# Performance work log

Measured on AMD Instinct MI355X. Metric: run time of the kernel, lower is better.

Reference implementation:

```python
"""Hybrid chunk-causal streaming-encoder trunk: 4 interleaved residual layers.

Layer i uses token mixer (i mod 2): 0 -> multi-scale retention (RetNet, chunkwise
recurrent form, chunk = 64), 1 -> stick-breaking attention (strictly causal, no
softmax, no positional encoding, 128-query blocks). Every layer is
  x = x + Mixer(RMSNorm(x));  x = x + SwiGLU(RMSNorm(x)).

Inputs:
  x            (BATCH, SEQ, D_MODEL)
  mix_norm     (DEPTH, D_MODEL)          pre-mixer RMSNorm gains
  ffn_norm     (DEPTH, D_MODEL)          pre-FFN RMSNorm gains
  ret_w_in     (N_RET, D_MODEL, 6144)    combined q|k|v|gate projection
  ret_out_norm (N_RET, RET_HEADS, RET_V_DIM) per-head output RMSNorm gains
  ret_w_o      (N_RET, 2048, D_MODEL)
  sb_w_in      (N_SB, D_MODEL, 3*D_MODEL) combined q|k|v projection
  sb_q_norm    (N_SB, SB_HEAD_DIM)       QK-norm gains
  sb_k_norm    (N_SB, SB_HEAD_DIM)
  sb_w_o       (N_SB, D_MODEL, D_MODEL)
  ffn_w_in     (DEPTH, D_MODEL, 2*FFN_HIDDEN) combined gate|up
  ffn_w_out    (DEPTH, FFN_HIDDEN, D_MODEL)
Output: (BATCH, SEQ, D_MODEL)
"""
import jax, jax.numpy as jnp
from jax import lax

D_MODEL = 1024
BATCH = 16
SEQ = 2048
DEPTH = 4

CHUNK = 64
N_MIXERS = 2
RET_HEADS = 4
RET_QK_DIM = 256
RET_V_DIM = 512
RET_IN = 2 * RET_HEADS * RET_QK_DIM + 2 * RET_HEADS * RET_V_DIM
SB_HEADS = 16
SB_HEAD_DIM = D_MODEL // SB_HEADS
SB_QBLOCK = 128
FFN_HIDDEN = -(-(8 * D_MODEL) // (3 * 256)) * 256
ROPE_THETA = 10000.0
EPS = 1e-6
N_RET = (DEPTH + 1) // 2
N_SB = DEPTH // 2


def rms_norm(x, gain):
    xf = x.astype(jnp.float32)
    y = xf * lax.rsqrt(jnp.mean(xf * xf, axis=-1, keepdims=True) + EPS)
    return (y * gain.astype(jnp.float32)).astype(x.dtype)


def rotary(x, positions):
    d = x.shape[-1]
    inv_freq = 1.0 / (ROPE_THETA ** (jnp.arange(0, d // 2, dtype=jnp.float32) / (d // 2)))
    ang = positions.astype(jnp.float32)[:, None] * inv_freq[None, :]
    cos = jnp.cos(ang)[None, :, None, :].astype(x.dtype)
    sin = jnp.sin(ang)[None, :, None, :].astype(x.dtype)
    x1, x2 = x[..., : d // 2], x[..., d // 2:]
    return jnp.concatenate([x1 * cos - x2 * sin, x1 * sin + x2 * cos], axis=-1)


def retention(h, w_in, out_gain, w_o):
    """Multi-scale retention, chunkwise recurrent, chunk-causal (whole own chunk visible)."""
    B, S, _ = h.shape
    H, DK, DV, C = RET_HEADS, RET_QK_DIM, RET_V_DIM, CHUNK
    N = S // C
    proj = h @ w_in
    q, k, v, g = jnp.split(proj, [H * DK, 2 * H * DK, 2 * H * DK + H * DV], axis=-1)
    pos = jnp.arange(S)
    q = rotary(q.reshape(B, S, H, DK), pos)
    k = rotary(k.reshape(B, S, H, DK), pos) * (DK ** -0.5)
    v = v.reshape(B, S, H, DV)
    to_chunks = lambda t: t.reshape(B, N, C, H, t.shape[-1]).transpose(1, 0, 3, 2, 4)
    qc, kc, vc = to_chunks(q), to_chunks(k), to_chunks(v)

    log_gamma = jnp.log(1.0 - 2.0 ** (-5.0 - jnp.arange(H, dtype=jnp.float32)))
    idx = jnp.arange(C, dtype=jnp.float32)
    intra = jnp.exp(log_gamma[:, None, None] * jnp.abs(idx[:, None] - idx[None, :])).astype(q.dtype)
    q_decay = jnp.exp(log_gamma[:, None] * (idx + 1.0)).astype(q.dtype)
    k_decay = jnp.exp(log_gamma[:, None] * (C - 1.0 - idx)).astype(q.dtype)
    chunk_decay = jnp.exp(log_gamma * C).astype(q.dtype)

    scores = jnp.einsum('nbhcd,nbhed->nbhce', qc, kc) * intra
    inner = jnp.einsum('nbhce,nbhev->nbhcv', scores, vc)

    def step(state, xs):
        qn, kn, vn = xs
        cross = jnp.einsum('bhcd,bhdv->bhcv', qn * q_decay[None, :, :, None], state)
        new_state = state * chunk_decay[None, :, None, None] + jnp.einsum(
            'bhcd,bhcv->bhdv', kn * k_decay[None, :, :, None], vn)
        return new_state, cross

    state0 = jnp.zeros((B, H, DK, DV), dtype=q.dtype)
    _, cross = lax.scan(step, state0, (qc, kc, vc))
    o = (inner + cross).transpose(1, 0, 3, 2, 4).reshape(B, S, H, DV)
    o = rms_norm(o, out_gain)
    o = o.reshape(B, S, H * DV) * jax.nn.silu(g)
    return o @ w_o


def stick_breaking(h, w_in, q_gain, k_gain, w_o):
    """Stick-breaking attention, strictly causal, swept in 128-query blocks."""
    B, S, _ = h.shape
    H, DH, QB = SB_HEADS, SB_HEAD_DIM, SB_QBLOCK
    q, k, v = jnp.split(h @ w_in, 3, axis=-1)
    heads = lambda t: t.reshape(B, S, H, DH).transpose(0, 2, 1, 3)
    q = rms_norm(heads(q), q_gain)
    k = rms_norm(heads(k), k_gain)
    v = heads(v)
    scale = DH ** -0.5
    outs = []
    for blk in range(S // QB):
        t0 = blk * QB
        kend = t0 + QB
        z = jnp.einsum('bhtd,bhsd->bhts', q[:, :, t0:kend], k[:, :, :kend]).astype(jnp.float32) * scale
        t_pos = t0 + jnp.arange(QB)
        s_pos = jnp.arange(kend)
        mask = s_pos[None, :] < t_pos[:, None]
        log_stay = jnp.where(mask, jax.nn.log_sigmoid(-z), 0.0)
        later = lax.cumsum(log_stay, axis=3, reverse=True) - log_stay
        weight = jnp.where(mask, jnp.exp(jax.nn.log_sigmoid(z) + later), 0.0)
        outs.append(jnp.einsum('bhts,bhsd->bhtd', weight.astype(v.dtype), v[:, :, :kend]))
    o = jnp.concatenate(outs, axis=2).transpose(0, 2, 1, 3).reshape(B, S, H * DH)
    return o @ w_o


def swiglu(h, w_in, w_out):
    gate, up = jnp.split(h @ w_in, 2, axis=-1)
    return (jax.nn.silu(gate) * up) @ w_out


def setup_inputs(seed: int = 0) -> dict:
    key = jax.random.key(seed)
    ks = jax.random.split(key, 12)
    nrm = lambda k, shape, fan_in: jax.random.normal(k, shape, jnp.float32) * (fan_in ** -0.5)
    gain = lambda k, shape: 1.0 + 0.02 * jax.random.normal(k, shape, jnp.float32)
    return {
        "x": jax.random.normal(ks[0], (BATCH, SEQ, D_MODEL), jnp.float32),
        "mix_norm": gain(ks[1], (DEPTH, D_MODEL)),
        "ffn_norm": gain(ks[2], (DEPTH, D_MODEL)),
        "ret_w_in": nrm(ks[3], (N_RET, D_MODEL, RET_IN), D_MODEL),
        "ret_out_norm": gain(ks[4], (N_RET, RET_HEADS, RET_V_DIM)),
        "ret_w_o": nrm(ks[5], (N_RET, RET_HEADS * RET_V_DIM, D_MODEL), RET_HEADS * RET_V_DIM),
        "sb_w_in": nrm(ks[6], (N_SB, D_MODEL, 3 * D_MODEL), D_MODEL),
        "sb_q_norm": gain(ks[7], (N_SB, SB_HEAD_DIM)),
        "sb_k_norm": gain(ks[8], (N_SB, SB_HEAD_DIM)),
        "sb_w_o": nrm(ks[9], (N_SB, D_MODEL, D_MODEL), D_MODEL),
        "ffn_w_in": nrm(ks[10], (DEPTH, D_MODEL, 2 * FFN_HIDDEN), D_MODEL),
        "ffn_w_out": nrm(ks[11], (DEPTH, FFN_HIDDEN, D_MODEL), FFN_HIDDEN),
    }


def reference(x, mix_norm, ffn_norm, ret_w_in, ret_out_norm, ret_w_o,
              sb_w_in, sb_q_norm, sb_k_norm, sb_w_o, ffn_w_in, ffn_w_out):
    for i in range(DEPTH):
        h = rms_norm(x, mix_norm[i])
        j = i // N_MIXERS
        if i % N_MIXERS == 0:
            x = x + retention(h, ret_w_in[j], ret_out_norm[j], ret_w_o[j])
        else:
            x = x + stick_breaking(h, sb_w_in[j], sb_q_norm[j], sb_k_norm[j], sb_w_o[j])
        x = x + swiglu(rms_norm(x, ffn_norm[i]), ffn_w_in[i], ffn_w_out[i])
    return x
```

## Files before the change

kernel.hip:

```cpp
#include <hip/hip_runtime.h>
#include <hip/hip_cooperative_groups.h>
#include <cstdio>
#include <cstdint>
namespace cg = cooperative_groups;
constexpr int MTOK = 32768, DM = 1024, SEQ = 2048, FFH = 2816;
constexpr float EPSN = 1e-6f;
constexpr float C2SB = 0.125f * 1.4426950408889634f;
__device__ __forceinline__ int opaque_tid() { int t = threadIdx.x; asm volatile("" : "+v"(t)); return t; }
namespace pg8 {
#define PG8_LAS __attribute__((address_space(3)))
typedef unsigned short bf16_t;
typedef short bf16x8 __attribute__((ext_vector_type(8)));
typedef float f32x4 __attribute__((ext_vector_type(4)));
typedef unsigned u32x4 __attribute__((ext_vector_type(4)));
constexpr int BM = 256, BK = 64, HALF = 128, HTB = HALF * BK * 2  , STAGE_BYTES = 8 * HTB, NXCD = 8, WGM = 8;

__host__ __device__ __forceinline__ int lds_byte(int r, int c) { const int st = (r >> 4) * 2 + (c >> 5), rr = r & 15, cc = c & 31, ob = rr * 64 + cc * 2; return st * 1024 + (ob ^ (((ob >> 9) & 1) << 5)); }
__host__ __device__ __forceinline__ void stage_rc(int b, int& R, int& C) { const int st = b / 1024, sb = b % 1024, swz = sb ^ (((sb >> 9) & 1) << 5); R = (st >> 1) * 16 + swz / 64; C = (st & 1) * 32 + (swz % 64) / 2; }
__host__ __device__ __forceinline__ int perm32(int rho) { const int n = rho >> 4, i = rho & 15; return 8 * (i >> 2) + 4 * n + (i & 3); }

struct Unit { int pm, pn; };
struct Gemm { const bf16_t* A; const bf16_t* Bt; int M, N, K; };

struct StaticOrder {
// ... 355 lines not shown
#define XB_SPIN_CAP (1u << 18)

__device__ __forceinline__ unsigned xb_ld(unsigned* p)              { return __hip_atomic_load(p, __ATOMIC_RELAXED, __HIP_MEMORY_SCOPE_AGENT); }
__device__ __forceinline__ unsigned xb_add(unsigned* p, unsigned v) { return __hip_atomic_fetch_add(p, v, __ATOMIC_RELAXED, __HIP_MEMORY_SCOPE_AGENT); }
__device__ __forceinline__ unsigned xb_xcc_id() { return (unsigned)__builtin_amdgcn_s_getreg((3 << 11) | 20) & 0xFu; }
#define XB_SPIN(cond, bar) do { unsigned _sp = 0; while (cond) { __builtin_amdgcn_s_sleep(1); \
    if ((++_sp & 255u) == 0u) { if (xb_ld(&(bar)[XB_TMO])) break; if (_sp > XB_SPIN_CAP) { atomicAdd(&(bar)[XB_TMO], 1u); break; } } } } while (0)

struct XcdBarrier {
    unsigned* bar; unsigned x;
    volatile LAS unsigned* st;
};

__device__ __forceinline__ XcdBarrier xcd_barrier_post(unsigned* bar, volatile LAS unsigned* st) {
    XcdBarrier b; b.bar = bar; b.x = xb_xcc_id(); b.st = st;
    if (threadIdx.x == 0) (void)xb_add(&bar[XB_XCNT(b.x)], 1u);
    return b;
}
__device__ __forceinline__ void xcd_barrier_complete(unsigned* bar, unsigned x, unsigned& nloc, unsigned& nx) {
    const unsigned G = gridDim.x * gridDim.y * gridDim.z;
    unsigned sum, cnt, mine, sp = 0u;
    for (;;) {
        sum = 0u; cnt = 0u; mine = 0u;
#pragma unroll
        for (unsigned j = 0; j < 16; ++j) { const unsigned c = xb_ld(&bar[XB_XCNT(j)]); sum += c; cnt += (c > 0u) ? 1u : 0u; mine = (j == x) ? c : mine; }
        if (sum == G) break;
        __builtin_amdgcn_s_sleep(1);
        if ((++sp & 255u) == 0u) { if (xb_ld(&bar[XB_TMO])) break; if (sp > XB_SPIN_CAP) { atomicAdd(&bar[XB_TMO], 1u); break; } }
    }
    nloc = mine > 0u ? mine : 1u; nx = cnt > 0u ? cnt : 1u;
}

__device__ __forceinline__ void xcd_barrier(const XcdBarrier& b) {
    asm volatile("s_waitcnt vmcnt(0)" ::: "memory");
    __syncthreads();
    if (threadIdx.x == 0) {
        unsigned* bar = b.bar;
        __builtin_amdgcn_s_waitcnt(0);
        unsigned nloc = b.st[0], nx = b.st[1];
        if (nloc == 0u) { xcd_barrier_complete(bar, b.x, nloc, nx); b.st[0] = nloc; b.st[1] = nx; }
        const unsigned old = xb_add(&bar[XB_XSUB(b.x)], 1u);
        const unsigned gen = old / nloc;
        if (old + 1u == (gen + 1u) * nloc) {
            __builtin_amdgcn_fence(__ATOMIC_RELEASE, "agent");
            asm volatile("s_waitcnt vmcnt(0)" ::: "memory");
            const unsigned og = xb_add(&bar[XB_TOP], 1u);
            const unsigned tg = og / nx;
            if (og + 1u == (tg + 1u) * nx) xb_add(&bar[XB_TOPGEN], 1u);
            else XB_SPIN(xb_ld(&bar[XB_TOPGEN]) == tg, bar);
            __builtin_amdgcn_fence(__ATOMIC_ACQUIRE, "agent");
            xb_add(&bar[XB_XGEN(b.x)], 1u);
            asm volatile("s_waitcnt vmcnt(0)" ::: "memory");
        } else {
            XB_SPIN(xb_ld(&bar[XB_XGEN(b.x)]) == gen, bar);
            __builtin_amdgcn_fence(__ATOMIC_ACQUIRE, "agent");
            asm volatile("s_waitcnt vmcnt(0)" ::: "memory");
        }
    }
    __syncthreads();
}

constexpr size_t MiB = 1u << 20;
constexpr size_t WS_SSQ = 0;
constexpr size_t WS_SSQP = 2 * MiB;
constexpr size_t WS_W = 4 * MiB;
constexpr size_t W_MI = 0, W_MO = 12 * MiB, W_FI = 16 * MiB, W_FO = 27 * MiB;
constexpr size_t WS_XB = 38 * MiB;
constexpr size_t WS_ACT = 102 * MiB;
constexpr size_t WS_BAR = 486 * MiB;
constexpr size_t WS_RSTD = 486 * MiB + 65536;
constexpr size_t WS_END = 486 * MiB + 65536 + 131072;
constexpr int LDS_BYTES = 147456;

__device__ __forceinline__ int dest_row(int mode, int c) {
    if (mode == 1) { const int pn = c >> 8, l = c & 255; return (pn << 8) + ((l >> 5) & 1) * 128 + (l >> 6) * 32 + (l & 31); }
    if (mode == 2) { const int half = c >= FFH ? 1 : 0; const int hc = c - half * FFH; return ((hc >> 7) << 8) + half * 128 + (hc & 127); }
    return c;
}
__device__ __forceinline__ void transpose_item(const float* W, int K, int N, const float* gain, bf16_t* WT, int mode, LAS float* scr, int item, int lane) {
    const int nblk = N / 64, kb = item / nblk, nb = item % nblk, k0 = 64 * kb, n0 = 64 * nb;
    const int lr = lane >> 4, c4 = (lane & 15) * 4;
#pragma unroll 8
    for (int i = 0; i < 16; ++i) { const int r = 4 * i + lr; const float gv = gain ? gain[k0 + r] : 1.0f;
        const f32x4 v = *(const f32x4*)(W + (size_t)(k0 + r) * N + n0 + c4);
        LAS float* d = scr + r * 65 + c4; d[0] = v[0] * gv; d[1] = v[1] * gv; d[2] = v[2] * gv; d[3] = v[3] * gv; }
    asm volatile("s_waitcnt lgkmcnt(0)" ::: "memory");
    const int c = lane & 7;
#pragma unroll
    for (int j = 0; j < 8; ++j) { const int n = (lane >> 3) + 8 * j; const LAS float* sp = scr + (8 * c) * 65 + n;
        u32x4 o; o.x = cvtpk(sp[0 * 65], sp[1 * 65]); o.y = cvtpk(sp[2 * 65], sp[3 * 65]); o.z = cvtpk(sp[4 * 65], sp[5 * 65]); o.w = cvtpk(sp[6 * 65], sp[7 * 65]);
        *(u32x4*)(WT + (size_t)dest_row(mode, n0 + n) * K + k0 + 8 * c) = o; }
    asm volatile("s_waitcnt lgkmcnt(0)" ::: "memory");
}
struct Args { const float* in[12]; float* out; unsigned char* ws; };
__device__ __forceinline__ void conv_weights(const Args& a, int i, LAS unsigned char* L) {
    const int tid = opaque_tid(), lane = tid & 63, wave = tid >> 6;
    LAS float* scr = (LAS float*)(L + wave * 16640);
    const int gw = blockIdx.x * 8 + wave, NGW = gridDim.x * 8;
    const int j = i >> 1; const bool ret = !(i & 1);
    bf16_t* wbase = (bf16_t*)(a.ws + WS_W);
    const int I_MI = ret ? 16 * 96 : 16 * 48, I_MO = ret ? 32 * 16 : 16 * 16, I_FI = 16 * 88, I_FO = 44 * 16;
    const int total = I_MI + I_MO + I_FI + I_FO;
    for (int it = gw; it < total; it += NGW) {
        int r = it;
        if (r < I_MI) { if (ret) transpose_item(a.in[3] + (size_t)j * 1024 * 6144, 1024, 6144, a.in[1] + i * 1024, wbase + W_MI / 2, 0, scr, r, lane);
                        else     transpose_item(a.in[6] + (size_t)j * 1024 * 3072, 1024, 3072, a.in[1] + i * 1024, wbase + W_MI / 2, 1, scr, r, lane);
                        continue; }
        r -= I_MI;
        if (r < I_MO) { if (ret) transpose_item(a.in[5] + (size_t)j * 2048 * 1024, 2048, 1024, a.in[4] + (size_t)j * 2048, wbase + W_MO / 2, 0, scr, r, lane);
                        else     transpose_item(a.in[9] + (size_t)j * 1024 * 1024, 1024, 1024, nullptr, wbase + W_MO / 2, 0, scr, r, lane);
                        continue; }
        r -= I_MO;
        if (r < I_FI) { transpose_item(a.in[10] + (size_t)i * 1024 * 5632, 1024, 5632, a.in[2] + i * 1024, wbase + W_FI / 2, 2, scr, r, lane); continue; }
        r -= I_FI;
        transpose_item(a.in[11] + (size_t)i * FFH * 1024, FFH, 1024, nullptr, wbase + W_FO / 2, 0, scr, r, lane);
    }
}
__device__ __forceinline__ void x_pass(const float* x, bf16_t* xb, float* rstd) {
    const int tid = opaque_tid(), lane = tid & 63, wave = tid >> 6;
    const int gw = blockIdx.x * 8 + wave, NGW = gridDim.x * 8;
#pragma unroll 2
    for (int m = gw; m < MTOK; m += NGW) {
        const f32x4* xr = (const f32x4*)(x + (size_t)m * DM) + lane;
        f32x4 v[4]; float s = 0.f;
#pragma unroll
        for (int jj = 0; jj < 4; ++jj) { v[jj] = xr[64 * jj]; s += (v[jj][0] * v[jj][0] + v[jj][1] * v[jj][1]) + (v[jj][2] * v[jj][2] + v[jj][3] * v[jj][3]); }
#pragma unroll
        for (int o = 1; o < 64; o <<= 1) s += __shfl_xor(s, o);
        u32x2* o8 = (u32x2*)(xb + (size_t)m * DM) + lane;
#pragma unroll
        for (int jj = 0; jj < 4; ++jj) { u32x2 w; w.x = cvtpk(v[jj][0], v[jj][1]); w.y = cvtpk(v[jj][2], v[jj][3]); o8[64 * jj] = w; }
        if (lane == 0) rstd[m] = rsqrtf(s * (1.0f / 1024.0f) + EPSN);
    }
}

__device__ __forceinline__ void rstd_pass(const float* ssq, float* rstd) {
    const int tid = opaque_tid();
    for (int row = blockIdx.x * 512 + tid; row < MTOK; row += gridDim.x * 512) {
        const f32x4* p = (const f32x4*)(ssq + (size_t)row * 16);
        const f32x4 a = p[0], b = p[1], c = p[2], d = p[3];
        const float s = ((a[0] + a[1]) + (a[2] + a[3])) + ((b[0] + b[1]) + (b[2] + b[3])) + ((c[0] + c[1]) + (c[2] + c[3])) + ((d[0] + d[1]) + (d[2] + d[3]));
        rstd[row] = rsqrtf(s * (1.0f / 1024.0f) + EPSN);
    }
}
constexpr int R_Q = 0, R_K = 34816, R_V = 71680, R_P = 92160, R_O = 101376;
__device__ __forceinline__ float bf2f(short x) { return __uint_as_float(((unsigned)(unsigned short)x) << 16); }
__device__ __forceinline__ void ret_phase(LAS unsigned char* L, const bf16_t* Qp, const bf16_t* Kp, bf16_t* Vp, const bf16_t* Gp, float* ssqp) {
    const int tid0 = opaque_tid(), w = __builtin_amdgcn_readfirstlane(tid0 >> 6);
#define RET_LANES() int tid = tid0; asm volatile("" : "+v"(tid)); const int lane = tid & 63, l15 = lane & 15, quad = lane >> 4, tq = l15 >> 2, tp = l15 & 3; (void)tq; (void)tp; (void)quad; (void)l15
    for (int uidx = blockIdx.x; uidx < 256; uidx += gridDim.x) {
        const int vcu = (uidx & 7) * 32 + (uidx >> 3);
        const int bh = vcu >> 2, vs = vcu & 3, b = bh >> 2, h = bh & 3;
        const float lg = __builtin_amdgcn_logf(1.0f - __builtin_amdgcn_exp2f(-5.0f - (float)h));
        const float ginv = __builtin_amdgcn_exp2f(-lg);
        f32x4 S[16];
#pragma unroll
        for (int k = 0; k < 16; ++k) S[k] = (f32x4){0.f, 0.f, 0.f, 0.f};
        const float cdec = __builtin_amdgcn_exp2f(lg * 64.0f);
        const size_t rowb = (size_t)b * SEQ;
        const int tid = tid0;
        const bf16_t* qsrc = Qp + (rowb + (tid >> 5)) * 1024 + h * 256 + (tid & 31) * 8;
        const bf16_t* ksrc = Kp + (rowb + (tid >> 5)) * 1024 + h * 256 + (tid & 31) * 8;
        bf16_t* vsrc = Vp + (rowb + (tid >> 4)) * 2048 + h * 512 + vs * 128 + (tid & 15) * 8;
        const bf16_t* gsrc = Gp + (rowb + (tid >> 4)) * 2048 + h * 512 + vs * 128 + (tid & 15) * 8;
        u32x4 rq[4], rk[4], rv[2], rg[2];
#pragma unroll
        for (int i = 0; i < 4; ++i) { rq[i] = *(const u32x4*)(qsrc + (size_t)i * 16 * 1024); rk[i] = *(const u32x4*)(ksrc + (size_t)i * 16 * 1024); }
#pragma unroll
        for (int i = 0; i < 2; ++i) rv[i] = *(const u32x4*)(vsrc + (size_t)i * 32 * 2048);
#pragma unroll 1
        for (int n = 0; n < 32; ++n) {
            const size_t row0 = rowb + n * 64;
            { RET_LANES();
#pragma unroll
            for (int i = 0; i < 4; ++i) { *(LAS u32x4*)(L + R_Q + ((tid >> 5) + 16 * i) * 544 + (tid & 31) * 16) = rq[i]; *(LAS u32x4*)(L + R_K + ((tid >> 5) + 16 * i) * 576 + (tid & 31) * 16) = rk[i]; }
#pragma unroll
            for (int i = 0; i < 2; ++i) *(LAS u32x4*)(L + R_V + ((tid >> 4) + 32 * i) * 320 + (tid & 15) * 16) = rv[i];
            }
            __syncthreads();
            if (n < 31) {
                const size_t adv = (size_t)(n + 1) * 64;
#pragma unroll
                for (int i = 0; i < 4; ++i) { rq[i] = *(const u32x4*)(qsrc + (adv + 16 * i) * 1024); rk[i] = *(const u32x4*)(ksrc + (adv + 16 * i) * 1024); }
#pragma unroll
                for (int i = 0; i < 2; ++i) rv[i] = *(const u32x4*)(vsrc + (adv + 32 * i) * 2048);
            }
            __builtin_amdgcn_sched_barrier(0);
            {
                RET_LANES();
                const int cb = w >> 1, eb0 = (w & 1) * 2;
                f32x4 sc0 = (f32x4){0.f, 0.f, 0.f, 0.f}, sc1 = sc0;
#pragma unroll
                for (int ks = 0; ks < 8; ++ks) {
                    const bf16x8 a = *(const LAS bf16x8*)(L + R_Q + (16 * cb + l15) * 544 + (32 * ks + 8 * quad) * 2);
                    const bf16x8 b0 = *(const LAS bf16x8*)(L + R_K + (16 * eb0 + l15) * 576 + (32 * ks + 8 * quad) * 2);
                    const bf16x8 b1 = *(const LAS bf16x8*)(L + R_K + (16 * (eb0 + 1) + l15) * 576 + (32 * ks + 8 * quad) * 2);
                    sc0 = MFMA16(b0, a, sc0); sc1 = MFMA16(b1, a, sc1);
                }
                const int c = 16 * cb + l15;
                float p0[4], p1[4];
#pragma unroll
                for (int i = 0; i < 4; ++i) { const int e0 = 16 * eb0 + 4 * quad + i, e1 = e0 + 16;
                    const float d0 = (float)(c > e0 ? c - e0 : e0 - c), d1 = (float)(c > e1 ? c - e1 : e1 - c);
                    p0[i] = sc0[i] * __builtin_amdgcn_exp2f(lg * d0); p1[i] = sc1[i] * __builtin_amdgcn_exp2f(lg * d1); }
                u32x2 w0, w1; w0.x = cvtpk(p0[0], p0[1]); w0.y = cvtpk(p0[2], p0[3]); w1.x = cvtpk(p1[0], p1[1]); w1.y = cvtpk(p1[2], p1[3]);
                *(LAS u32x2*)(L + R_P + c * 144 + (16 * eb0 + 4 * quad) * 2) = w0;
                *(LAS u32x2*)(L + R_P + c * 144 + (16 * (eb0 + 1) + 4 * quad) * 2) = w1;
            }
            __builtin_amdgcn_sched_barrier(0);
#pragma unroll
            for (int i = 0; i < 2; ++i) rg[i] = *(const u32x4*)(gsrc + ((size_t)n * 64 + 32 * i) * 2048);
            f32x4 oa[4]; bf16x8 bvs[2];
            { RET_LANES();
#pragma unroll
            for (int cb = 0; cb < 4; ++cb) oa[cb] = (f32x4){0.f, 0.f, 0.f, 0.f};
            {
                const LAS unsigned char* qb = L + R_Q + l15 * 544 + (8 * quad) * 2;
                bf16x8 qa[2][4];
#pragma unroll
                for (int cb = 0; cb < 4; ++cb) qa[0][cb] = *(const LAS bf16x8*)(qb + cb * 16 * 544);
#pragma unroll
                for (int ks = 0; ks < 8; ++ks) {
                    const int cu = ks & 1, nx = cu ^ 1;
                    if (ks < 7) {
#pragma unroll
                        for (int cb = 0; cb < 4; ++cb) qa[nx][cb] = *(const LAS bf16x8*)(qb + cb * 16 * 544 + (ks + 1) * 64);
                    }
                    __builtin_amdgcn_sched_barrier(0);
                    u32x4 bp; bp.x = cvtpk(S[2 * ks][0], S[2 * ks][1]); bp.y = cvtpk(S[2 * ks][2], S[2 * ks][3]); bp.z = cvtpk(S[2 * ks + 1][0], S[2 * ks + 1][1]); bp.w = cvtpk(S[2 * ks + 1][2], S[2 * ks + 1][3]);
                    const bf16x8 bst = __builtin_bit_cast(bf16x8, bp);
#pragma unroll
                    for (int cb = 0; cb < 4; ++cb) oa[cb] = MFMA16(bst, qa[cu][cb], oa[cb]);
                    __builtin_amdgcn_sched_barrier(0);
                }
            }
#pragma unroll
            for (int cb = 0; cb < 4; ++cb) oa[cb] = oa[cb] * __builtin_amdgcn_exp2f(lg * (float)(16 * cb + l15 + 1));
            }
            __builtin_amdgcn_sched_barrier(0);
            bf16x8 bvf[2];
            { RET_LANES();
#pragma unroll
            for (int ks = 0; ks < 2; ++ks) {
                const s16x4 vlo = trrd(L + R_V + (32 * ks + 8 * quad + tq) * 320 + (16 * w + 4 * tp) * 2);
                const s16x4 vhi = trrd(L + R_V + (32 * ks + 8 * quad + 4 + tq) * 320 + (16 * w + 4 * tp) * 2);
                bvf[ks] = cat8(vlo, vhi);
                float dj = __builtin_amdgcn_exp2f(lg * (float)(63 - 32 * ks - 8 * quad));
                float f[8] = {bf2f(vlo[0]), bf2f(vlo[1]), bf2f(vlo[2]), bf2f(vlo[3]), bf2f(vhi[0]), bf2f(vhi[1]), bf2f(vhi[2]), bf2f(vhi[3])};
#pragma unroll
                for (int q = 0; q < 8; ++q) { f[q] *= dj; dj *= ginv; }
                u32x4 sv; sv.x = cvtpk(f[0], f[1]); sv.y = cvtpk(f[2], f[3]); sv.z = cvtpk(f[4], f[5]); sv.w = cvtpk(f[6], f[7]);
                bvs[ks] = __builtin_bit_cast(bf16x8, sv);
            }
            }
            __builtin_amdgcn_sched_barrier(0);
            __builtin_amdgcn_sched_barrier(0);
            { RET_LANES();
#pragma unroll
            for (int k = 0; k < 16; ++k) S[k] = S[k] * cdec;
            {
                const LAS unsigned char* kb = L + R_K + (8 * quad + tq) * 576 + (8 * tp) * 2;
                s16x4 klo[2][4], khi[2][4];
#pragma unroll
                for (int kk = 0; kk < 4; ++kk) { klo[0][kk] = trrd((LAS unsigned char*)kb + (kk >> 1) * 64 + (kk & 1) * 8); khi[0][kk] = trrd((LAS unsigned char*)kb + 4 * 576 + (kk >> 1) * 64 + (kk & 1) * 8); }
#pragma unroll
                for (int g = 0; g < 8; ++g) {
                    const int cu = g & 1, nx = cu ^ 1;
                    if (g < 7) { const int ks1 = (g + 1) >> 2, k41 = (g + 1) & 3;
#pragma unroll
                        for (int kk = 0; kk < 4; ++kk) { klo[nx][kk] = trrd((LAS unsigned char*)kb + ks1 * 32 * 576 + ((4 * k41 + kk) >> 1) * 64 + (kk & 1) * 8); khi[nx][kk] = trrd((LAS unsigned char*)kb + ks1 * 32 * 576 + 4 * 576 + ((4 * k41 + kk) >> 1) * 64 + (kk & 1) * 8); }
                    }
                    __builtin_amdgcn_sched_barrier(0);
#pragma unroll
                    for (int kk = 0; kk < 4; ++kk) S[4 * (g & 3) + kk] = MFMA16(cat8(klo[cu][kk], khi[cu][kk]), bvs[g >> 2], S[4 * (g & 3) + kk]);
                    __builtin_amdgcn_sched_barrier(0);
                }
            }
            }
            __syncthreads();
            { RET_LANES();
#pragma unroll
            for (int ks = 0; ks < 2; ++ks) {
                bf16x8 pa[4];
#pragma unroll
                for (int cb = 0; cb < 4; ++cb) pa[cb] = *(const LAS bf16x8*)(L + R_P + (16 * cb + l15) * 144 + (32 * ks + 8 * quad) * 2);
#pragma unroll
                for (int cb = 0; cb < 4; ++cb) oa[cb] = MFMA16(bvf[ks], pa[cb], oa[cb]);
            }
#pragma unroll
            for (int cb = 0; cb < 4; ++cb) { u32x2 ow; ow.x = cvtpk(oa[cb][0], oa[cb][1]); ow.y = cvtpk(oa[cb][2], oa[cb][3]);
                *(LAS u32x2*)(L + R_O + (16 * cb + l15) * 272 + (16 * w + 4 * quad) * 2) = ow; }
            }
            __syncthreads();
            { RET_LANES();
#pragma unroll
            for (int i = 0; i < 2; ++i) {
                const int row = (tid >> 4) + 32 * i;
                const u32x4 o = *(const LAS u32x4*)(L + R_O + row * 272 + (tid & 15) * 16);
                const u32x4 g = rg[i];
                const float ov[8] = {bflo(o.x), bfhi(o.x), bflo(o.y), bfhi(o.y), bflo(o.z), bfhi(o.z), bflo(o.w), bfhi(o.w)};
                const float gv[8] = {bflo(g.x), bfhi(g.x), bflo(g.y), bfhi(g.y), bflo(g.z), bfhi(g.z), bflo(g.w), bfhi(g.w)};
                float ss = 0.f; float y[8];
#pragma unroll
                for (int q = 0; q < 8; ++q) { ss += ov[q] * ov[q]; y[q] = ov[q] * gv[q]; }
                u32x4 yv; yv.x = cvtpk(y[0], y[1]); yv.y = cvtpk(y[2], y[3]); yv.z = cvtpk(y[4], y[5]); yv.w = cvtpk(y[6], y[7]);
                *(u32x4*)(vsrc + ((size_t)n * 64 + 32 * i) * 2048) = yv;
                ss += __shfl_xor(ss, 1); ss += __shfl_xor(ss, 2); ss += __shfl_xor(ss, 4); ss += __shfl_xor(ss, 8);
                if ((tid & 15) == 0) ssqp[(row0 + row) * 16 + h * 4 + vs] = ss;
            }
            }
        }
        __syncthreads();
    }
}
#undef RET_LANES
constexpr int SB_KP = 144, SB_VP = 192, SB_KS = 64 * SB_KP, SB_VS = 64 * SB_VP, SB_VOFF = 6 * SB_KS, SB_FLAG = SB_VOFF + 6 * SB_VS;
constexpr float SB_STOP = 1.0995116e12f;
__device__ __forceinline__ void sb_tile(LAS unsigned char* Kb, LAS unsigned char* Vb, const bf16x8 (&qf)[4], f32x16& o0, f32x16& o1, float& carry,
                                        int kt, int q0, int qabs, int pir, int hf, int g1, int tq, int tp) {
    f32x16 s0, s1;
#pragma unroll
    for (int i = 0; i < 16; ++i) { s0[i] = 0.f; s1[i] = 0.f; }
#pragma unroll
    for (int ks = 0; ks < 4; ++ks) {
        const bf16x8 a0 = *(const LAS bf16x8*)(Kb + pir * SB_KP + (16 * ks + 8 * hf) * 2);
        const bf16x8 a1 = *(const LAS bf16x8*)(Kb + (pir + 16) * SB_KP + (16 * ks + 8 * hf) * 2);
        s0 = MFMA32(a0, qf[ks], s0); s1 = MFMA32(a1, qf[ks], s1);
    }
    const int kbase = 64 * kt + 32 * hf;
    if (64 * kt + 63 >= q0) {
#pragma unroll
        for (int i = 0; i < 16; ++i) { if (!(kbase + i < qabs)) s0[i] = -1e30f; if (!(kbase + 16 + i < qabs)) s1[i] = -1e30f; }
    }
    float dl = 1.0f;
#pragma unroll
    for (int i = 15; i >= 0; --i) { const float e = __builtin_amdgcn_exp2f(s1[i]); dl *= (1.0f + e); s1[i] = e * __builtin_amdgcn_rcpf(dl); }
#pragma unroll
    for (int i = 15; i >= 0; --i) { const float e = __builtin_amdgcn_exp2f(s0[i]); dl *= (1.0f + e); s0[i] = e * __builtin_amdgcn_rcpf(dl); }
    const float pdl = __shfl_xor(dl, 32);
    const float fac = __builtin_amdgcn_rcpf(carry * (hf == 0 ? pdl : 1.0f));
    carry = carry * dl * pdl;
#pragma unroll
    for (int mb = 0; mb < 2; ++mb)
#pragma unroll
        for (int s = 0; s < 2; ++s) {
            u32x4 pw;
            if (mb == 0) { pw.x = cvtpk(s0[8 * s + 0] * fac, s0[8 * s + 1] * fac); pw.y = cvtpk(s0[8 * s + 2] * fac, s0[8 * s + 3] * fac); pw.z = cvtpk(s0[8 * s + 4] * fac, s0[8 * s + 5] * fac); pw.w = cvtpk(s0[8 * s + 6] * fac, s0[8 * s + 7] * fac); }
            else         { pw.x = cvtpk(s1[8 * s + 0] * fac, s1[8 * s + 1] * fac); pw.y = cvtpk(s1[8 * s + 2] * fac, s1[8 * s + 3] * fac); pw.z = cvtpk(s1[8 * s + 4] * fac, s1[8 * s + 5] * fac); pw.w = cvtpk(s1[8 * s + 6] * fac, s1[8 * s + 7] * fac); }
            const bf16x8 pk = __builtin_bit_cast(bf16x8, pw);
            const int krow = 32 * hf + 16 * mb + 8 * s + tq;
            { const s16x4 vlo = trrd(Vb + krow * SB_VP + (16 * g1 + 4 * tp) * 2), vhi = trrd(Vb + (krow + 4) * SB_VP + (16 * g1 + 4 * tp) * 2);
              o0 = MFMA32(cat8(vlo, vhi), pk, o0); }
            { const s16x4 vlo = trrd(Vb + krow * SB_VP + (32 + 16 * g1 + 4 * tp) * 2), vhi = trrd(Vb + (krow + 4) * SB_VP + (32 + 16 * g1 + 4 * tp) * 2);
              o1 = MFMA32(cat8(vlo, vhi), pk, o1); }
        }
}
__device__ __forceinline__ void sb_phase(LAS unsigned char* L, const bf16_t* Qp, const bf16_t* Kp, const bf16_t* Vp, bf16_t* Op) {
    const int tid = opaque_tid(), lane = tid & 63, w = __builtin_amdgcn_readfirstlane(tid >> 6), n = lane & 31, hf = lane >> 5, g1 = (lane >> 4) & 1, tq = (lane & 15) >> 2, tp = lane & 3;
    const int pir = 32 * ((n >> 2) & 1) + (n & 3) + 4 * (n >> 3);
    const int sr = tid >> 3, sch = tid & 7;
    LAS unsigned* flags = (LAS unsigned*)(L + SB_FLAG);
    for (int bh = blockIdx.x; bh < 256; bh += gridDim.x) {
        const int b = bh >> 4, h = bh & 15;
        const size_t tb = (size_t)b * SEQ;
        const bf16_t* kcol = Kp + (tb + sr) * 1024 + h * 64 + sch * 8;
        const bf16_t* vcol = Vp + (tb + sr) * 1024 + h * 64 + sch * 8;
        u32x4 kreg[6], vreg[6]; bf16x8 qn[4];
#pragma unroll
        for (int ks = 0; ks < 4; ++ks) qn[ks] = *(const bf16x8*)(Qp + (tb + 256 * 7 + 32 * w + n) * 1024 + h * 64 + 16 * ks + 8 * hf);
        { const int lo = 4 * 7 - 2;
#pragma unroll
          for (int j = 0; j < 6; ++j) { kreg[j] = *(const u32x4*)(kcol + (size_t)(lo + j) * 64 * 1024); vreg[j] = *(const u32x4*)(vcol + (size_t)(lo + j) * 64 * 1024); } }
#pragma unroll 1
        for (int kq = 7; kq >= 0; --kq) {
            int lo = 4 * kq - 2; if (lo < 0) lo = 0;
            const int q0 = 256 * kq + 32 * w, qabs = q0 + n;
            bf16x8 qf[4];
#pragma unroll
            for (int ks = 0; ks < 4; ++ks) qf[ks] = qn[ks];
#pragma unroll
            for (int j = 0; j < 6; ++j) { *(LAS u32x4*)(L + j * SB_KS + sr * SB_KP + sch * 16) = kreg[j]; *(LAS u32x4*)(L + SB_VOFF + j * SB_VS + sr * SB_VP + sch * 16) = vreg[j]; }
            __syncthreads();
            if (kq > 0) { int nlo = 4 * (kq - 1) - 2; if (nlo < 0) nlo = 0; const int ncnt = 4 * (kq - 1) + 4 - nlo;
#pragma unroll
                for (int ks = 0; ks < 4; ++ks) qn[ks] = *(const bf16x8*)(Qp + (tb + 256 * (kq - 1) + 32 * w + n) * 1024 + h * 64 + 16 * ks + 8 * hf);
#pragma unroll
                for (int j = 0; j < 6; ++j) if (j < ncnt) { kreg[j] = *(const u32x4*)(kcol + (size_t)(nlo + j) * 64 * 1024); vreg[j] = *(const u32x4*)(vcol + (size_t)(nlo + j) * 64 * 1024); } }
            f32x16 o0, o1;
#pragma unroll
            for (int i = 0; i < 16; ++i) { o0[i] = 0.f; o1[i] = 0.f; }
            float carry = 1.0f;
            int kt = (q0 + 30) >> 6; bool done = false;
#pragma unroll 1
            for (; kt >= lo; --kt) {
                sb_tile(L + (kt - lo) * SB_KS, L + SB_VOFF + (kt - lo) * SB_VS, qf, o0, o1, carry, kt, q0, qabs, pir, hf, g1, tq, tp);
                if (__all(carry >= SB_STOP)) { done = true; break; }
            }
            bool need = !done && lo > 0;
            if (lane == 0) flags[w] = need ? 1u : 0u;
            __syncthreads();
            int flo = lo;
#pragma unroll 1
            for (;;) {
                unsigned any = 0;
#pragma unroll
                for (int q = 0; q < 8; ++q) any |= flags[q];
                if (!any) break;
                --flo;
                const u32x4 kx = *(const u32x4*)(kcol + (size_t)flo * 64 * 1024), vx = *(const u32x4*)(vcol + (size_t)flo * 64 * 1024);
                __syncthreads();
                *(LAS u32x4*)(L + sr * SB_KP + sch * 16) = kx; *(LAS u32x4*)(L + SB_VOFF + sr * SB_VP + sch * 16) = vx;
                __syncthreads();
                if (need) {
                    sb_tile(L, L + SB_VOFF, qf, o0, o1, carry, flo, q0, qabs, pir, hf, g1, tq, tp);
                    if (__all(carry >= SB_STOP) || flo == 0) need = false;
                }
                if (lane == 0) flags[w] = need ? 1u : 0u;
                __syncthreads();
            }
            bf16_t* orow = Op + (tb + qabs) * 1024 + h * 64;
#pragma unroll
            for (int g4 = 0; g4 < 4; ++g4) {
                u32x2 w0, w1; w0.x = cvtpk(o0[4 * g4], o0[4 * g4 + 1]); w0.y = cvtpk(o0[4 * g4 + 2], o0[4 * g4 + 3]); w1.x = cvtpk(o1[4 * g4], o1[4 * g4 + 1]); w1.y = cvtpk(o1[4 * g4 + 2], o1[4 * g4 + 3]);
                *(u32x2*)(orow + 8 * g4 + 4 * hf) = w0; *(u32x2*)(orow + 32 + 8 * g4 + 4 * hf) = w1;
            }
        }
        __syncthreads();
    }
}

__global__ void __launch_bounds__(512, 2) fwd_kernel(Args a) {
    extern __shared__ __attribute__((aligned(16))) unsigned char lds[];
    LAS unsigned char* L = (LAS unsigned char*)lds;
    cg::grid_group grid = cg::this_grid();
    const int G = gridDim.x, bx = blockIdx.x;
    { unsigned char* ws0 = a.ws; x_pass(a.in[0], (bf16_t*)(ws0 + WS_XB), (float*)(ws0 + WS_RSTD)); }
    conv_weights(a, 0, L);
    unsigned* barw = (unsigned*)(a.ws + WS_BAR);
    volatile LAS unsigned* bst = (volatile LAS unsigned*)(L + LDS_BYTES - 64);
    if (bx == 0) { for (int u = threadIdx.x; u < XCD_BAR_WORDS; u += 512) barw[u] = 0u; }
    if (threadIdx.x < 2) bst[threadIdx.x] = 0u;
    grid.sync();
    const XcdBarrier bar = xcd_barrier_post(barw, bst);
#define GSYNC() xcd_barrier(bar)
#pragma unroll 1
    for (int i = 0; i < 4; ++i) {
        const int j = i >> 1; const bool ret = !(i & 1);
        if (i > 0) { conv_weights(a, i, L); rstd_pass((const float*)(a.ws + WS_SSQ), (float*)(a.ws + WS_RSTD)); GSYNC(); }
        size_t zoff = 0; asm volatile("" : "+s"(zoff)); unsigned char* ws = a.ws + zoff;
        float* ssq = (float*)(ws + WS_SSQ); float* ssqp = (float*)(ws + WS_SSQP); float* rstd = (float*)(ws + WS_RSTD);
        bf16_t* wb = (bf16_t*)(ws + WS_W); bf16_t* xb = (bf16_t*)(ws + WS_XB); bf16_t* act = (bf16_t*)(ws + WS_ACT);
        bf16_t* W_mi = wb + W_MI / 2; bf16_t* W_mo = wb + W_MO / 2; bf16_t* W_fi = wb + W_FI / 2; bf16_t* W_fo = wb + W_FO / 2;
        const bf16_t* moA; int moK;
        if (ret) {
            { pg8::Gemm g{xb, W_mi, MTOK, 6144, 1024}; pg8::StaticOrder S; S.init(MTOK, 6144, G, bx);
              pg8::EpiRetProj E{act, rstd};
              pg8::gemm_phase<pg8::EpiRetProj, pg8::StaticOrder, true, true>(L, g, S, E); }
            GSYNC();
            ret_phase(L, act, act + (size_t)MTOK * 1024, act + (size_t)MTOK * 2048, act + (size_t)MTOK * 4096, ssqp);
            GSYNC();
            moA = act + (size_t)MTOK * 2048; moK = 2048;
        } else {
// ... 46 lines not shown
```

Measured before the change: 4.392 ms.

## Warp-specialize retention chunk loop into producer and state-update wave groups

The retention phase is split so waves 4-7 handle global loads of Q/K/V/gate, the intra-chunk QK^T decay scores, and the gated output/sum-of-squares epilogue. Waves 0-3 each own two 16-column V slices of the recurrent state and do the inter-chunk and intra-chunk output MFMAs plus the state update. The aim is to overlap memory traffic and score computation with the state-carrying MFMA chain across chunks. In exchange each state wave holds twice the accumulator registers, the load waves take on twice as many rows each, and the barrier choreography between the two groups becomes more intricate.

```diff
diff --git a/kernel.hip b/kernel.hip
--- a/kernel.hip
+++ b/kernel.hip
@@ -531,69 +531,95 @@
         const int vcu = (uidx & 7) * 32 + (uidx >> 3);
         const int bh = vcu >> 2, vs = vcu & 3, b = bh >> 2, h = bh & 3;
         const float lg = __builtin_amdgcn_logf(1.0f - __builtin_amdgcn_exp2f(-5.0f - (float)h));
-        const float ginv = __builtin_amdgcn_exp2f(-lg);
-        f32x4 S[16];
-#pragma unroll
-        for (int k = 0; k < 16; ++k) S[k] = (f32x4){0.f, 0.f, 0.f, 0.f};
-        const float cdec = __builtin_amdgcn_exp2f(lg * 64.0f);
         const size_t rowb = (size_t)b * SEQ;
-        const int tid = tid0;
-        const bf16_t* qsrc = Qp + (rowb + (tid >> 5)) * 1024 + h * 256 + (tid & 31) * 8;
-        const bf16_t* ksrc = Kp + (rowb + (tid >> 5)) * 1024 + h * 256 + (tid & 31) * 8;
-        bf16_t* vsrc = Vp + (rowb + (tid >> 4)) * 2048 + h * 512 + vs * 128 + (tid & 15) * 8;
-        const bf16_t* gsrc = Gp + (rowb + (tid >> 4)) * 2048 + h * 512 + vs * 128 + (tid & 15) * 8;
-        u32x4 rq[4], rk[4], rv[2], rg[2];
-#pragma unroll
-        for (int i = 0; i < 4; ++i) { rq[i] = *(const u32x4*)(qsrc + (size_t)i * 16 * 1024); rk[i] = *(const u32x4*)(ksrc + (size_t)i * 16 * 1024); }
-#pragma unroll
-        for (int i = 0; i < 2; ++i) rv[i] = *(const u32x4*)(vsrc + (size_t)i * 32 * 2048);
+        if (w >= 4) {
+            int ht = tid0 - 256; asm volatile("" : "+v"(ht));
+            const bf16_t* qsrc = Qp + (rowb + (ht >> 5)) * 1024 + h * 256 + (ht & 31) * 8;
+            const bf16_t* ksrc = Kp + (rowb + (ht >> 5)) * 1024 + h * 256 + (ht & 31) * 8;
+            bf16_t* vsrc = Vp + (rowb + (ht >> 4)) * 2048 + h * 512 + vs * 128 + (ht & 15) * 8;
+            const bf16_t* gsrc = Gp + (rowb + (ht >> 4)) * 2048 + h * 512 + vs * 128 + (ht & 15) * 8;
+            u32x4 rq[8], rk[8], rv[4], rg[4];
+#pragma unroll
+            for (int i = 0; i < 8; ++i) { rq[i] = *(const u32x4*)(qsrc + (size_t)i * 8 * 1024); rk[i] = *(const u32x4*)(ksrc + (size_t)i * 8 * 1024); }
+#pragma unroll
+            for (int i = 0; i < 4; ++i) rv[i] = *(const u32x4*)(vsrc + (size_t)i * 16 * 2048);
 #pragma unroll 1
-        for (int n = 0; n < 32; ++n) {
-            const size_t row0 = rowb + n * 64;
-            { RET_LANES();
-#pragma unroll
-            for (int i = 0; i < 4; ++i) { *(LAS u32x4*)(L + R_Q + ((tid >> 5) + 16 * i) * 544 + (tid & 31) * 16) = rq[i]; *(LAS u32x4*)(L + R_K + ((tid >> 5) + 16 * i) * 576 + (tid & 31) * 16) = rk[i]; }
-#pragma unroll
-            for (int i = 0; i < 2; ++i) *(LAS u32x4*)(L + R_V + ((tid >> 4) + 32 * i) * 320 + (tid & 15) * 16) = rv[i];
-            }
-            __syncthreads();
-            if (n < 31) {
-                const size_t adv = (size_t)(n + 1) * 64;
-#pragma unroll
-                for (int i = 0; i < 4; ++i) { rq[i] = *(const u32x4*)(qsrc + (adv + 16 * i) * 1024); rk[i] = *(const u32x4*)(ksrc + (adv + 16 * i) * 1024); }
-#pragma unroll
-                for (int i = 0; i < 2; ++i) rv[i] = *(const u32x4*)(vsrc + (adv + 32 * i) * 2048);
-            }
-            __builtin_amdgcn_sched_barrier(0);
-            {
-                RET_LANES();
-                const int cb = w >> 1, eb0 = (w & 1) * 2;
-                f32x4 sc0 = (f32x4){0.f, 0.f, 0.f, 0.f}, sc1 = sc0;
+            for (int n = 0; n < 32; ++n) {
+                const size_t row0 = rowb + n * 64;
+                { RET_LANES(); const int hl = tid - 256;
+#pragma unroll
+                for (int i = 0; i < 8; ++i) { *(LAS u32x4*)(L + R_Q + ((hl >> 5) + 8 * i) * 544 + (hl & 31) * 16) = rq[i]; *(LAS u32x4*)(L + R_K + ((hl >> 5) + 8 * i) * 576 + (hl & 31) * 16) = rk[i]; }
+#pragma unroll
+                for (int i = 0; i < 4; ++i) *(LAS u32x4*)(L + R_V + ((hl >> 4) + 16 * i) * 320 + (hl & 15) * 16) = rv[i];
+                }
+                __syncthreads();
+#pragma unroll
+                for (int i = 0; i < 4; ++i) rg[i] = *(const u32x4*)(gsrc + ((size_t)n * 64 + 16 * i) * 2048);
+                if (n < 31) {
+                    const size_t adv = (size_t)(n + 1) * 64;
+#pragma unroll
+                    for (int i = 0; i < 8; ++i) { rq[i] = *(const u32x4*)(qsrc + (adv + 8 * i) * 1024); rk[i] = *(const u32x4*)(ksrc + (adv + 8 * i) * 1024); }
+#pragma unroll
+                    for (int i = 0; i < 4; ++i) rv[i] = *(const u32x4*)(vsrc + (adv + 16 * i) * 2048);
+                }
+                __builtin_amdgcn_sched_barrier(0);
+                { RET_LANES();
+                const int cb = w - 4;
+                f32x4 sc[4];
+#pragma unroll
+                for (int eb = 0; eb < 4; ++eb) sc[eb] = (f32x4){0.f, 0.f, 0.f, 0.f};
 #pragma unroll
                 for (int ks = 0; ks < 8; ++ks) {
                     const bf16x8 a = *(const LAS bf16x8*)(L + R_Q + (16 * cb + l15) * 544 + (32 * ks + 8 * quad) * 2);
-                    const bf16x8 b0 = *(const LAS bf16x8*)(L + R_K + (16 * eb0 + l15) * 576 + (32 * ks + 8 * quad) * 2);
-                    const bf16x8 b1 = *(const LAS bf16x8*)(L + R_K + (16 * (eb0 + 1) + l15) * 576 + (32 * ks + 8 * quad) * 2);
-                    sc0 = MFMA16(b0, a, sc0); sc1 = MFMA16(b1, a, sc1);
+                    bf16x8 kf[4];
+#pragma unroll
+                    for (int eb = 0; eb < 4; ++eb) kf[eb] = *(const LAS bf16x8*)(L + R_K + (16 * eb + l15) * 576 + (32 * ks + 8 * quad) * 2);
+#pragma unroll
+                    for (int eb = 0; eb < 4; ++eb) sc[eb] = MFMA16(kf[eb], a, sc[eb]);
                 }
                 const int c = 16 * cb + l15;
-                float p0[4], p1[4];
-#pragma unroll
-                for (int i = 0; i < 4; ++i) { const int e0 = 16 * eb0 + 4 * quad + i, e1 = e0 + 16;
-                    const float d0 = (float)(c > e0 ? c - e0 : e0 - c), d1 = (float)(c > e1 ? c - e1 : e1 - c);
-                    p0[i] = sc0[i] * __builtin_amdgcn_exp2f(lg * d0); p1[i] = sc1[i] * __builtin_amdgcn_exp2f(lg * d1); }
-                u32x2 w0, w1; w0.x = cvtpk(p0[0], p0[1]); w0.y = cvtpk(p0[2], p0[3]); w1.x = cvtpk(p1[0], p1[1]); w1.y = cvtpk(p1[2], p1[3]);
-                *(LAS u32x2*)(L + R_P + c * 144 + (16 * eb0 + 4 * quad) * 2) = w0;
-                *(LAS u32x2*)(L + R_P + c * 144 + (16 * (eb0 + 1) + 4 * quad) * 2) = w1;
+#pragma unroll
+                for (int eb = 0; eb < 4; ++eb) { float p[4];
+#pragma unroll
+                    for (int i = 0; i < 4; ++i) { const int e = 16 * eb + 4 * quad + i; const float d = (float)(c > e ? c - e : e - c); p[i] = sc[eb][i] * __builtin_amdgcn_exp2f(lg * d); }
+                    u32x2 pw; pw.x = cvtpk(p[0], p[1]); pw.y = cvtpk(p[2], p[3]);
+                    *(LAS u32x2*)(L + R_P + c * 144 + (16 * eb + 4 * quad) * 2) = pw; }
+                }
+                __syncthreads();
+                __syncthreads();
+                { RET_LANES(); const int hl = tid - 256;
+#pragma unroll
+                for (int i = 0; i < 4; ++i) {
+                    const int row = (hl >> 4) + 16 * i;
+                    const u32x4 o = *(const LAS u32x4*)(L + R_O + row * 272 + (hl & 15) * 16);
+                    const u32x4 g = rg[i];
+                    const float ov[8] = {bflo(o.x), bfhi(o.x), bflo(o.y), bfhi(o.y), bflo(o.z), bfhi(o.z), bflo(o.w), bfhi(o.w)};
+                    const float gv[8] = {bflo(g.x), bfhi(g.x), bflo(g.y), bfhi(g.y), bflo(g.z), bfhi(g.z), bflo(g.w), bfhi(g.w)};
+                    float ss = 0.f; float y[8];
+#pragma unroll
+                    for (int q = 0; q < 8; ++q) { ss += ov[q] * ov[q]; y[q] = ov[q] * gv[q]; }
+                    u32x4 yv; yv.x = cvtpk(y[0], y[1]); yv.y = cvtpk(y[2], y[3]); yv.z = cvtpk(y[4], y[5]); yv.w = cvtpk(y[6], y[7]);
+                    *(u32x4*)(vsrc + ((size_t)n * 64 + 16 * i) * 2048) = yv;
+                    ss += __shfl_xor(ss, 1); ss += __shfl_xor(ss, 2); ss += __shfl_xor(ss, 4); ss += __shfl_xor(ss, 8);
+                    if ((hl & 15) == 0) ssqp[(row0 + row) * 16 + h * 4 + vs] = ss;
+                }
+                }
             }
-            __builtin_amdgcn_sched_barrier(0);
-#pragma unroll
-            for (int i = 0; i < 2; ++i) rg[i] = *(const u32x4*)(gsrc + ((size_t)n * 64 + 32 * i) * 2048);
-            f32x4 oa[4]; bf16x8 bvs[2];
-            { RET_LANES();
-#pragma unroll
-            for (int cb = 0; cb < 4; ++cb) oa[cb] = (f32x4){0.f, 0.f, 0.f, 0.f};
-            {
+        } else {
+            const float ginv = __builtin_amdgcn_exp2f(-lg);
+            const float cdec = __builtin_amdgcn_exp2f(lg * 64.0f);
+            f32x4 S[2][16];
+#pragma unroll
+            for (int nb = 0; nb < 2; ++nb)
+#pragma unroll
+                for (int k = 0; k < 16; ++k) S[nb][k] = (f32x4){0.f, 0.f, 0.f, 0.f};
+#pragma unroll 1
+            for (int n = 0; n < 32; ++n) {
+                __syncthreads();
+                f32x4 oa[4][2];
+                { RET_LANES();
+#pragma unroll
+                for (int cb = 0; cb < 4; ++cb) { oa[cb][0] = (f32x4){0.f, 0.f, 0.f, 0.f}; oa[cb][1] = oa[cb][0]; }
                 const LAS unsigned char* qb = L + R_Q + l15 * 544 + (8 * quad) * 2;
                 bf16x8 qa[2][4];
 #pragma unroll
@@ -606,38 +632,40 @@
                         for (int cb = 0; cb < 4; ++cb) qa[nx][cb] = *(const LAS bf16x8*)(qb + cb * 16 * 544 + (ks + 1) * 64);
                     }
                     __builtin_amdgcn_sched_barrier(0);
-                    u32x4 bp; bp.x = cvtpk(S[2 * ks][0], S[2 * ks][1]); bp.y = cvtpk(S[2 * ks][2], S[2 * ks][3]); bp.z = cvtpk(S[2 * ks + 1][0], S[2 * ks + 1][1]); bp.w = cvtpk(S[2 * ks + 1][2], S[2 * ks + 1][3]);
-                    const bf16x8 bst = __builtin_bit_cast(bf16x8, bp);
-#pragma unroll
-                    for (int cb = 0; cb < 4; ++cb) oa[cb] = MFMA16(bst, qa[cu][cb], oa[cb]);
+                    bf16x8 bst[2];
+#pragma unroll
+                    for (int nb = 0; nb < 2; ++nb) { u32x4 bp; bp.x = cvtpk(S[nb][2 * ks][0], S[nb][2 * ks][1]); bp.y = cvtpk(S[nb][2 * ks][2], S[nb][2 * ks][3]); bp.z = cvtpk(S[nb][2 * ks + 1][0], S[nb][2 * ks + 1][1]); bp.w = cvtpk(S[nb][2 * ks + 1][2], S[nb][2 * ks + 1][3]);
+                        bst[nb] = __builtin_bit_cast(bf16x8, bp); }
+#pragma unroll
+                    for (int cb = 0; cb < 4; ++cb) { oa[cb][0] = MFMA16(bst[0], qa[cu][cb], oa[cb][0]); oa[cb][1] = MFMA16(bst[1], qa[cu][cb], oa[cb][1]); }
                     __builtin_amdgcn_sched_barrier(0);
                 }
-            }
-#pragma unroll
-            for (int cb = 0; cb < 4; ++cb) oa[cb] = oa[cb] * __builtin_amdgcn_exp2f(lg * (float)(16 * cb + l15 + 1));
-            }
-            __builtin_amdgcn_sched_barrier(0);
-            bf16x8 bvf[2];
-            { RET_LANES();
-#pragma unroll
-            for (int ks = 0; ks < 2; ++ks) {
-                const s16x4 vlo = trrd(L + R_V + (32 * ks + 8 * quad + tq) * 320 + (16 * w + 4 * tp) * 2);
-                const s16x4 vhi = trrd(L + R_V + (32 * ks + 8 * quad + 4 + tq) * 320 + (16 * w + 4 * tp) * 2);
-                bvf[ks] = cat8(vlo, vhi);
-                float dj = __builtin_amdgcn_exp2f(lg * (float)(63 - 32 * ks - 8 * quad));
-                float f[8] = {bf2f(vlo[0]), bf2f(vlo[1]), bf2f(vlo[2]), bf2f(vlo[3]), bf2f(vhi[0]), bf2f(vhi[1]), bf2f(vhi[2]), bf2f(vhi[3])};
-#pragma unroll
-                for (int q = 0; q < 8; ++q) { f[q] *= dj; dj *= ginv; }
-                u32x4 sv; sv.x = cvtpk(f[0], f[1]); sv.y = cvtpk(f[2], f[3]); sv.z = cvtpk(f[4], f[5]); sv.w = cvtpk(f[6], f[7]);
-                bvs[ks] = __builtin_bit_cast(bf16x8, sv);
-            }
-            }
-            __builtin_amdgcn_sched_barrier(0);
-            __builtin_amdgcn_sched_barrier(0);
-            { RET_LANES();
-#pragma unroll
-            for (int k = 0; k < 16; ++k) S[k] = S[k] * cdec;
-            {
+#pragma unroll
+                for (int cb = 0; cb < 4; ++cb) { const float dc = __builtin_amdgcn_exp2f(lg * (float)(16 * cb + l15 + 1)); oa[cb][0] = oa[cb][0] * dc; oa[cb][1] = oa[cb][1] * dc; }
+                }
+                __builtin_amdgcn_sched_barrier(0);
+                bf16x8 bvs[2][2];
+                { RET_LANES();
+#pragma unroll
+                for (int ks = 0; ks < 2; ++ks)
+#pragma unroll
+                    for (int nb = 0; nb < 2; ++nb) {
+                        const s16x4 vlo = trrd(L + R_V + (32 * ks + 8 * quad + tq) * 320 + (32 * w + 16 * nb + 4 * tp) * 2);
+                        const s16x4 vhi = trrd(L + R_V + (32 * ks + 8 * quad + 4 + tq) * 320 + (32 * w + 16 * nb + 4 * tp) * 2);
+                        float dj = __builtin_amdgcn_exp2f(lg * (float)(63 - 32 * ks - 8 * quad));
+                        float f[8] = {bf2f(vlo[0]), bf2f(vlo[1]), bf2f(vlo[2]), bf2f(vlo[3]), bf2f(vhi[0]), bf2f(vhi[1]), bf2f(vhi[2]), bf2f(vhi[3])};
+#pragma unroll
+                        for (int q = 0; q < 8; ++q) { f[q] *= dj; dj *= ginv; }
+                        u32x4 sv; sv.x = cvtpk(f[0], f[1]); sv.y = cvtpk(f[2], f[3]); sv.z = cvtpk(f[4], f[5]); sv.w = cvtpk(f[6], f[7]);
+                        bvs[ks][nb] = __builtin_bit_cast(bf16x8, sv);
+                    }
+                }
+                __builtin_amdgcn_sched_barrier(0);
+                { RET_LANES();
+#pragma unroll
+                for (int nb = 0; nb < 2; ++nb)
+#pragma unroll
+                    for (int k = 0; k < 16; ++k) S[nb][k] = S[nb][k] * cdec;
                 const LAS unsigned char* kb = L + R_K + (8 * quad + tq) * 576 + (8 * tp) * 2;
                 s16x4 klo[2][4], khi[2][4];
 #pragma unroll
@@ -651,42 +679,34 @@
                     }
                     __builtin_amdgcn_sched_barrier(0);
 #pragma unroll
-                    for (int kk = 0; kk < 4; ++kk) S[4 * (g & 3) + kk] = MFMA16(cat8(klo[cu][kk], khi[cu][kk]), bvs[g >> 2], S[4 * (g & 3) + kk]);
+                    for (int kk = 0; kk < 4; ++kk) { const bf16x8 ka = cat8(klo[cu][kk], khi[cu][kk]);
+                        S[0][4 * (g & 3) + kk] = MFMA16(ka, bvs[g >> 2][0], S[0][4 * (g & 3) + kk]); S[1][4 * (g & 3) + kk] = MFMA16(ka, bvs[g >> 2][1], S[1][4 * (g & 3) + kk]); }
                     __builtin_amdgcn_sched_barrier(0);
                 }
-            }
-            }
-            __syncthreads();
-            { RET_LANES();
-#pragma unroll
-            for (int ks = 0; ks < 2; ++ks) {
-                bf16x8 pa[4];
-#pragma unroll
-                for (int cb = 0; cb < 4; ++cb) pa[cb] = *(const LAS bf16x8*)(L + R_P + (16 * cb + l15) * 144 + (32 * ks + 8 * quad) * 2);
-#pragma unroll
-                for (int cb = 0; cb < 4; ++cb) oa[cb] = MFMA16(bvf[ks], pa[cb], oa[cb]);
-            }
-#pragma unroll
-            for (int cb = 0; cb < 4; ++cb) { u32x2 ow; ow.x = cvtpk(oa[cb][0], oa[cb][1]); ow.y = cvtpk(oa[cb][2], oa[cb][3]);
-                *(LAS u32x2*)(L + R_O + (16 * cb + l15) * 272 + (16 * w + 4 * quad) * 2) = ow; }
-            }
-            __syncthreads();
-            { RET_LANES();
-#pragma unroll
-            for (int i = 0; i < 2; ++i) {
-                const int row = (tid >> 4) + 32 * i;
-                const u32x4 o = *(const LAS u32x4*)(L + R_O + row * 272 + (tid & 15) * 16);
-                const u32x4 g = rg[i];
-                const float ov[8] = {bflo(o.x), bfhi(o.x), bflo(o.y), bfhi(o.y), bflo(o.z), bfhi(o.z), bflo(o.w), bfhi(o.w)};
-                const float gv[8] = {bflo(g.x), bfhi(g.x), bflo(g.y), bfhi(g.y), bflo(g.z), bfhi(g.z), bflo(g.w), bfhi(g.w)};
-                float ss = 0.f; float y[8];
-#pragma unroll
-                for (int q = 0; q < 8; ++q) { ss += ov[q] * ov[q]; y[q] = ov[q] * gv[q]; }
-                u32x4 yv; yv.x = cvtpk(y[0], y[1]); yv.y = cvtpk(y[2], y[3]); yv.z = cvtpk(y[4], y[5]); yv.w = cvtpk(y[6], y[7]);
-                *(u32x4*)(vsrc + ((size_t)n * 64 + 32 * i) * 2048) = yv;
-                ss += __shfl_xor(ss, 1); ss += __shfl_xor(ss, 2); ss += __shfl_xor(ss, 4); ss += __shfl_xor(ss, 8);
-                if ((tid & 15) == 0) ssqp[(row0 + row) * 16 + h * 4 + vs] = ss;
-            }
+                }
+                __syncthreads();
+                { RET_LANES();
+#pragma unroll
+                for (int ks = 0; ks < 2; ++ks) {
+                    bf16x8 pa[4];
+#pragma unroll
+                    for (int cb = 0; cb < 4; ++cb) pa[cb] = *(const LAS bf16x8*)(L + R_P + (16 * cb + l15) * 144 + (32 * ks + 8 * quad) * 2);
+#pragma unroll
+                    for (int nb = 0; nb < 2; ++nb) {
+                        const s16x4 vlo = trrd(L + R_V + (32 * ks + 8 * quad + tq) * 320 + (32 * w + 16 * nb + 4 * tp) * 2);
+                        const s16x4 vhi = trrd(L + R_V + (32 * ks + 8 * quad + 4 + tq) * 320 + (32 * w + 16 * nb + 4 * tp) * 2);
+                        const bf16x8 bv = cat8(vlo, vhi);
+#pragma unroll
+                        for (int cb = 0; cb < 4; ++cb) oa[cb][nb] = MFMA16(bv, pa[cb], oa[cb][nb]);
+                    }
+                }
+#pragma unroll
+                for (int cb = 0; cb < 4; ++cb)
+#pragma unroll
+                    for (int nb = 0; nb < 2; ++nb) { u32x2 ow; ow.x = cvtpk(oa[cb][nb][0], oa[cb][nb][1]); ow.y = cvtpk(oa[cb][nb][2], oa[cb][nb][3]);
+                        *(LAS u32x2*)(L + R_O + (16 * cb + l15) * 272 + (32 * w + 16 * nb + 4 * quad) * 2) = ow; }
+                }
+                __syncthreads();
             }
         }
         __syncthreads();
```

Measured after the change: 4.352 ms, median of 2. About the same (-0.9%).
